# Optimization experiments

Measured on AMD Instinct MI355X. Metric: run time of the kernel, lower is better.

The kernel has to match this reference:

```python
import jax, jax.numpy as jnp
from jax import lax
import numpy as np

D_MODEL = 1024
BATCH = 4
SEQ = 8192
DEPTH = 4

GRID_W = 64
CTX_LEN = 256
N_MIXERS = 4
D_FF = -(-8 * D_MODEL // (3 * 256)) * 256
DEEPNORM_ALPHA = (2 * DEPTH) ** 0.25
DEEPNORM_BETA = (8 * DEPTH) ** -0.25
LN_EPS = 1e-5
RMS_EPS = 1e-6
ROPE_BASE = 10000.0
CHUNK = 64
NEG_INF = -1e30

RET_HEADS = 4
RET_DK = D_MODEL // RET_HEADS
RET_DV = 2 * RET_DK
NA_HEADS = 16
NA_DH = D_MODEL // NA_HEADS
NA_WIN_ROWS = 8
NA_WIN_COLS = 16
NA_QBLOCK_W = 16
NA_BAND_W = NA_QBLOCK_W + NA_WIN_COLS
MLA_HEADS = 16
MLA_NOPE = 64
MLA_ROPE = 32
MLA_V = 64
MLA_Q_LORA = 512
MLA_KV_LORA = 256
MLA_QBLOCK = 128
HG_EXPAND = 128
HG_HEADS = D_MODEL // HG_EXPAND
HG_DI = D_MODEL // HG_HEADS
HG_FDIM = HG_HEADS * HG_EXPAND


def layer_norm(x, g, b):
    xf = x.astype(jnp.float32)
    xc = xf - jnp.mean(xf, -1, keepdims=True)
    var = jnp.mean(xc * xc, -1, keepdims=True)
    return (xc * lax.rsqrt(var + LN_EPS) * g.astype(jnp.float32) + b.astype(jnp.float32)).astype(x.dtype)


def rms_norm(x, g=None):
    xf = x.astype(jnp.float32)
    y = xf * lax.rsqrt(jnp.mean(xf * xf, -1, keepdims=True) + RMS_EPS)
    if g is not None:
        y = y * g.astype(jnp.float32)
    return y.astype(x.dtype)


def modulate(h, shift, scale):
    return h * (1 + scale) + shift


def axial_rope(n_tokens, rot_dim):
    t = jnp.arange(n_tokens)
    rows = (t // GRID_W).astype(jnp.float32)
    cols = (t % GRID_W).astype(jnp.float32)
    n_freq = rot_dim // 4
    inv = ROPE_BASE ** (-jnp.arange(n_freq, dtype=jnp.float32) / n_freq)
    ang = jnp.concatenate([rows[:, None] * inv, cols[:, None] * inv], -1)
    return jnp.cos(ang)[:, None, :], jnp.sin(ang)[:, None, :]


def apply_rope(x, cos, sin):
    x1, x2 = jnp.split(x.astype(jnp.float32), 2, axis=-1)
    return jnp.concatenate([x1 * cos - x2 * sin, x1 * sin + x2 * cos], -1).astype(x.dtype)


def chunk_gla(q, k, v, log_f, s0):
    B, H, L, dk = q.shape
    dv = v.shape[-1]
    n = L // CHUNK

    def to_chunks(a):
        return a.astype(jnp.float32).reshape(B, H, n, CHUNK, a.shape[-1]).transpose(2, 0, 1, 3, 4)

    mask = jnp.tril(jnp.ones((CHUNK, CHUNK), bool))

    def step(S, inp):
        qi, ki, vi, gi = inp
        b = jnp.cumsum(gi, axis=-2)
        b_last = b[..., -1:, :]
        q_d = qi * jnp.exp(b)
        att = jnp.where(mask, jnp.einsum('bhtk,bhsk->bhts', q_d, ki * jnp.exp(-b)), 0.0)
        o = jnp.einsum('bhts,bhsv->bhtv', att, vi) + jnp.einsum('bhtk,bhkv->bhtv', q_d, S)
        S_new = jnp.exp(b_last[..., 0, :])[..., None] * S + jnp.einsum('bhsk,bhsv->bhkv', ki * jnp.exp(b_last - b), vi)
        return S_new, o

    S_fin, oc = lax.scan(step, s0, (to_chunks(q), to_chunks(k), to_chunks(v), to_chunks(log_f)))
    return oc.transpose(1, 2, 0, 3, 4).reshape(B, H, L, dv), S_fin


def bidirectional_scan(ctx_terms, lat_terms):
    qc, kcf, kcb, vc, gcf, gcb = ctx_terms
    ql, klf, klb, vl, glf, glb = lat_terms
    B, H, _, dk = qc.shape
    s0 = jnp.zeros((B, H, dk, vc.shape[-1]), jnp.float32)
    flip = lambda t: jnp.flip(t, axis=2)
    o_cf, s_cf = chunk_gla(qc, kcf, vc, gcf, s0)
    o_cb, s_cb = chunk_gla(flip(qc), flip(kcb), flip(vc), flip(gcb), s0)
    o_lf, _ = chunk_gla(ql, klf, vl, glf, s_cf)
    o_lb, _ = chunk_gla(flip(ql), flip(klb), flip(vl), flip(glb), s_cb)
    return o_cf + flip(o_cb), o_lf + flip(o_lb)


def retention_mixer(a_ctx, a_lat, w_in, decay_param, w_out, want_ctx):
    B, L, _ = a_lat.shape
    hk, hv = RET_HEADS * RET_DK, RET_HEADS * RET_DV
    log_gamma = -jnp.exp(decay_param.astype(jnp.float32))

    def project(a, rope):
        n = a.shape[1]
        q, k, v, g = jnp.split(a @ w_in, [hk, 2 * hk, 2 * hk + hv], axis=-1)
        q = q.reshape(B, n, RET_HEADS, RET_DK)
        k = k.reshape(B, n, RET_HEADS, RET_DK)
        if rope is not None:
            q, k = apply_rope(q, *rope), apply_rope(k, *rope)
        k = k * RET_DK ** -0.5
        v = v.reshape(B, n, RET_HEADS, RET_DV)
        decay = lambda lg: jnp.broadcast_to(lg[None, :, None, None], (B, RET_HEADS, n, RET_DK))
        qh, kh, vh = (t.transpose(0, 2, 1, 3) for t in (q, k, v))
        return (qh, kh, kh, vh, decay(log_gamma[0]), decay(log_gamma[1])), g

    ctx_terms, g_ctx = project(a_ctx, None)
    lat_terms, g_lat = project(a_lat, axial_rope(L, RET_DK))
    o_ctx, o_lat = bidirectional_scan(ctx_terms, lat_terms)

    def readout(o, g):
        n = o.shape[2]
        y = rms_norm(o).transpose(0, 2, 1, 3).reshape(B, n, hv).astype(g.dtype)
        return (jax.nn.silu(g) * y) @ w_out

    return (readout(o_ctx, g_ctx) if want_ctx else None), readout(o_lat, g_lat)


def neighbourhood_mixer(a_ctx, a_lat, w_qkv, rpb, w_out, want_ctx):
    B, L, _ = a_lat.shape
    Lc = a_ctx.shape[1]
    rows = L // GRID_W
    wr = min(NA_WIN_ROWS, rows)
    scale = NA_DH ** -0.5
    q, k, v = jnp.split(a_lat @ w_qkv, 3, axis=-1)
    grid = lambda t: t.reshape(B, rows, GRID_W, NA_HEADS, NA_DH)
    q, k, v = grid(q * scale), grid(k), grid(v)
    qc, kc, vc = (t.reshape(B, Lc, NA_HEADS, NA_DH) for t in jnp.split(a_ctx @ w_qkv, 3, axis=-1))

    n_cb = GRID_W // NA_QBLOCK_W
    band0 = np.clip(np.arange(n_cb) * NA_QBLOCK_W - NA_WIN_COLS // 2, 0, GRID_W - NA_BAND_W)
    kcol = band0[:, None] + np.arange(NA_BAND_W)
    qcol = np.arange(GRID_W).reshape(n_cb, NA_QBLOCK_W)
    wstart = np.clip(qcol - NA_WIN_COLS // 2, 0, GRID_W - NA_WIN_COLS)
    kc3 = kcol[:, None, :]
    col_ok = (kc3 >= wstart[..., None]) & (kc3 < wstart[..., None] + NA_WIN_COLS)
    c_idx = np.clip(kc3 - qcol[..., None] + NA_WIN_COLS - 1, 0, 2 * NA_WIN_COLS - 2)

    def row(r):
        rs = jnp.clip(r - wr // 2, 0, rows - wr)
        qr = lax.dynamic_index_in_dim(q, r, axis=1, keepdims=False).reshape(B, n_cb, NA_QBLOCK_W, NA_HEADS, NA_DH)
        kb = lax.dynamic_slice_in_dim(k, rs, wr, axis=1)[:, :, kcol]
        vb = lax.dynamic_slice_in_dim(v, rs, wr, axis=1)[:, :, kcol]
        r_idx = rs + jnp.arange(wr) - r + NA_WIN_ROWS - 1
        bias = rpb[:, r_idx[None, None, :, None], c_idx[:, :, None, :]]
        s_lat = jnp.einsum('bnqhd,brnkhd->bhnqrk', qr, kb).astype(jnp.float32) + bias[None].astype(jnp.float32)
        s_lat = jnp.where(col_ok[:, :, None, :], s_lat, NEG_INF).reshape(B, NA_HEADS, n_cb, NA_QBLOCK_W, wr * NA_BAND_W)
        s_ctx = jnp.einsum('bnqhd,bchd->bhnqc', qr, kc).astype(jnp.float32)
        p = jax.nn.softmax(jnp.concatenate([s_lat, s_ctx], -1), -1).astype(v.dtype)
        p_lat = p[..., :wr * NA_BAND_W].reshape(B, NA_HEADS, n_cb, NA_QBLOCK_W, wr, NA_BAND_W)
        o = jnp.einsum('bhnqrk,brnkhd->bnqhd', p_lat, vb) + jnp.einsum('bhnqc,bchd->bnqhd', p[..., wr * NA_BAND_W:], vc)
        return o.reshape(B, GRID_W, NA_HEADS * NA_DH)

    o_lat = lax.map(row, jnp.arange(rows)).transpose(1, 0, 2, 3).reshape(B, L, NA_HEADS * NA_DH)
    y_ctx = None
    if want_ctx:
        s = jnp.einsum('bqhd,bkhd->bhqk', qc * scale, kc).astype(jnp.float32)
        p = jax.nn.softmax(s, -1).astype(vc.dtype)
        y_ctx = jnp.einsum('bhqk,bkhd->bqhd', p, vc).reshape(B, Lc, NA_HEADS * NA_DH) @ w_out
    return y_ctx, o_lat @ w_out


def mla_mixer(a_ctx, a_lat, w_down, q_norm, kv_norm, w_uq, w_ukv, w_out, want_ctx):
    B, L, _ = a_lat.shape
    scale = (MLA_NOPE + MLA_ROPE) ** -0.5

    def project(a, rope):
        n = a.shape[1]
        cq, ckv, kr = jnp.split(a @ w_down, [MLA_Q_LORA, MLA_Q_LORA + MLA_KV_LORA], axis=-1)
        q = (rms_norm(cq, q_norm) @ w_uq).reshape(B, n, MLA_HEADS, MLA_NOPE + MLA_ROPE)
        kv = (rms_norm(ckv, kv_norm) @ w_ukv).reshape(B, n, MLA_HEADS, MLA_NOPE + MLA_V)
        q_nope, q_rope = jnp.split(q, [MLA_NOPE], axis=-1)
        k_nope, v = jnp.split(kv, [MLA_NOPE], axis=-1)
        kr = kr[:, :, None, :]
        if rope is not None:
            q_rope, kr = apply_rope(q_rope, *rope), apply_rope(kr, *rope)
        q = jnp.concatenate([q_nope, q_rope], -1) * scale
        k = jnp.concatenate([k_nope, jnp.broadcast_to(kr, (B, n, MLA_HEADS, MLA_ROPE))], -1)
        return q, k, v

    qc, kc, vc = project(a_ctx, None)
    ql, kl, vl = project(a_lat, axial_rope(L, MLA_ROPE))
    k_all = jnp.concatenate([kc, kl], axis=1)
    v_all = jnp.concatenate([vc, vl], axis=1)

    def attend(qb, keys, vals):
        s = jnp.einsum('bqhd,bkhd->bhqk', qb, keys).astype(jnp.float32)
        p = jax.nn.softmax(s, -1).astype(vals.dtype)
        return jnp.einsum('bhqk,bkhd->bqhd', p, vals)

    nb = L // MLA_QBLOCK
    qblocks = ql.reshape(B, nb, MLA_QBLOCK, MLA_HEADS, MLA_NOPE + MLA_ROPE).transpose(1, 0, 2, 3, 4)
    o = lax.map(lambda qb: attend(qb, k_all, v_all), qblocks)
    o_lat = o.transpose(1, 0, 2, 3, 4).reshape(B, L, MLA_HEADS * MLA_V)
    y_ctx = attend(qc, kc, vc).reshape(B, -1, MLA_HEADS * MLA_V) @ w_out if want_ctx else None
    return y_ctx, o_lat @ w_out


def hgrn2_mixer(a_ctx, a_lat, w_in, lower_bounds, norm_g, w_out, layer_idx, want_ctx):
    B = a_lat.shape[0]
    lb_soft = jax.nn.softmax(lower_bounds.astype(jnp.float32), axis=0)
    lb = (jnp.cumsum(lb_soft, axis=0) - lb_soft[0])[layer_idx]

    def project(a):
        n = a.shape[1]
        q, f_f, f_b, i, g = jnp.split(a @ w_in, [HG_FDIM, 2 * HG_FDIM, 3 * HG_FDIM, 3 * HG_FDIM + HG_HEADS * HG_DI], axis=-1)
        heads = lambda t, d: t.reshape(B, n, HG_HEADS, d).transpose(0, 2, 1, 3)
        q = heads(jax.nn.silu(q), HG_EXPAND) * HG_EXPAND ** -0.5

        def gate(f):
            forget = lb + (1 - lb) * jax.nn.sigmoid(f.astype(jnp.float32))
            return heads(1 - forget, HG_EXPAND), heads(jnp.log(forget), HG_EXPAND)

        kf, gf = gate(f_f)
        kb, gb = gate(f_b)
        return (q, kf, kb, heads(i, HG_DI), gf, gb), g
# ... rest of the reference not shown
```

## Files before the change

kernel.hip:

```cpp
#include <hip/hip_runtime.h>
#include <hip/hip_cooperative_groups.h>
#include <cstdio>
#include <cstdint>
namespace cg = cooperative_groups;

#define DI __device__ __forceinline__
DI int tid_() { int t = threadIdx.x; asm volatile("" : "+v"(t)); return t; }
typedef unsigned short bf16_t;
typedef short bf16x8 __attribute__((ext_vector_type(8)));
typedef short s16x4 __attribute__((ext_vector_type(4)));
typedef float f32x4 __attribute__((ext_vector_type(4)));
typedef float f32x16 __attribute__((ext_vector_type(16)));
typedef unsigned u32x4 __attribute__((ext_vector_type(4)));
typedef unsigned u32x2 __attribute__((ext_vector_type(2)));

constexpr int NTHR = 512;
constexpr int T_ALL = 33792, PB = 8448, LC = 256, LL = 8192, DM = 1024, FF = 2816;
constexpr float ALPHA = 1.681792830507429f;
constexpr float LOG2E = 1.4426950408889634f;
constexpr size_t MiB = 1048576;

struct Params {
  const float *x, *c, *ctx, *cctx, *ada_w, *ada_b, *ln_g, *ln_b, *w13, *w2;
  const float *ret_w_in, *ret_decay, *ret_w_out, *na_w_qkv, *na_rpb, *na_w_out;
  const float *mla_w_down, *mla_q_norm, *mla_kv_norm, *mla_w_uq, *mla_w_ukv, *mla_w_out;
  const float *hg_w_in, *hg_lb, *hg_norm_g, *hg_w_out;
  float* out; char* ws;
};

constexpr size_t OFF_MODS = 0;
constexpr size_t OFF_TABR = 512 * 1024;
constexpr size_t OFF_TABM = OFF_TABR + 65536;
constexpr size_t OFF_LBV = OFF_TABM + 8192;
constexpr size_t OFF_RS = OFF_LBV + 4096;
constexpr size_t OFF_BAR = 896 * 1024;
constexpr size_t OFF_HCTX = 1 * MiB;
constexpr size_t OFF_A = 5 * MiB;
constexpr size_t OFF_W0 = 71 * MiB;
constexpr size_t OFF_BIG = 104 * MiB;
constexpr size_t OFF_WR = OFF_BIG;
constexpr size_t OFF_S = 180 * MiB;
constexpr size_t WS_NEED = 512 * MiB;
constexpr size_t OFF_LNS = 510 * MiB;
constexpr size_t W0_RETIN = OFF_W0, W0_RETOUT = W0_RETIN + (size_t)6144 * 1024 * 2, W0_W13 = W0_RETOUT + (size_t)1024 * 2048 * 2, W0_W2 = W0_W13 + (size_t)5632 * 1024 * 2;
constexpr size_t SZ_W13 = (size_t)5632 * 1024 * 2, SZ_W2 = (size_t)1024 * 2816 * 2, SZ_SQ = (size_t)1024 * 1024 * 2;
constexpr size_t W1_QKV = OFF_WR, W1_OUT = W1_QKV + (size_t)3072 * 1024 * 2, W1_W13 = W1_OUT + SZ_SQ, W1_W2 = W1_W13 + SZ_W13;
constexpr size_t W2_DOWN = W1_W2 + SZ_W2, W2_UQ = W2_DOWN + (size_t)1024 * 1024 * 2, W2_UKV = W2_UQ + (size_t)1536 * 512 * 2, W2_OUT = W2_UKV + (size_t)2048 * 256 * 2, W2_W13 = W2_OUT + SZ_SQ, W2_W2 = W2_W13 + SZ_W13;
constexpr size_t W3_IN = W2_W2 + SZ_W2, W3_OUT = W3_IN + (size_t)5120 * 1024 * 2, W3_W13 = W3_OUT + SZ_SQ, W3_W2 = W3_W13 + SZ_W13, W3_END = W3_W2 + SZ_W2;
static_assert(W3_END <= OFF_S, "rest weights overflow");
static_assert(W0_W2 + SZ_W2 <= OFF_BIG, "W0 overflow");
constexpr size_t SZ_T2048 = (size_t)T_ALL * 2048 * 2, SZ_T1024 = (size_t)T_ALL * 1024 * 2;
constexpr size_t R_QK = OFF_BIG, R_V = R_QK + SZ_T2048, R_O = R_V + SZ_T2048;
static_assert(R_O + SZ_T2048 <= WS_NEED, "retention overflow");
constexpr size_t N_Q = OFF_S, N_K = N_Q + SZ_T1024, N_VT = N_K + SZ_T1024;
constexpr size_t M_D0 = OFF_S, M_Q = M_D0 + (size_t)T_ALL * 1024 * 2, M_K = M_Q + (size_t)T_ALL * 1536 * 2, M_VT = M_K + (size_t)T_ALL * 1536 * 2;
static_assert(M_VT + SZ_T1024 <= WS_NEED, "mla overflow");
constexpr size_t H_P = OFF_S;
static_assert(H_P + (size_t)T_ALL * 5120 * 2 <= WS_NEED, "hgrn overflow");
constexpr size_t F_U = OFF_S;

typedef float f32x2 __attribute__((ext_vector_type(2)));
typedef __bf16 bf16x2_t __attribute__((ext_vector_type(2)));
DI unsigned pk2(float lo, float hi) { const f32x2 v = {lo, hi}; const bf16x2_t r = __builtin_convertvector(v, bf16x2_t); return __builtin_bit_cast(unsigned, r); }
DI float bflo(unsigned u) { return __uint_as_float(u << 16); }
DI float bfhi(unsigned u) { return __uint_as_float(u & 0xffff0000u); }
DI float bf2f(bf16_t v) { return __uint_as_float(((unsigned)v) << 16); }
DI bf16_t f2bf(float x) { return (bf16_t)(pk2(x, 0.f) & 0xffffu); }
DI float siluf(float x) { return x / (1.f + __expf(-x)); }
DI f32x4 mfma16(bf16x8 a, bf16x8 b, f32x4 c) { return __builtin_amdgcn_mfma_f32_16x16x32_bf16(a, b, c, 0, 0, 0); }
DI f32x16 mfma32(bf16x8 a, bf16x8 b, f32x16 c) { return __builtin_amdgcn_mfma_f32_32x32x16_bf16(a, b, c, 0, 0, 0); }
DI bf16x8 cat44(s16x4 lo, s16x4 hi) { return __builtin_shufflevector(lo, hi, 0, 1, 2, 3, 4, 5, 6, 7); }
DI bf16x8 pack8(float a0, float a1, float a2, float a3, float a4, float a5, float a6, float a7) {
  u32x4 p; p.x = pk2(a0, a1); p.y = pk2(a2, a3); p.z = pk2(a4, a5); p.w = pk2(a6, a7); return __builtin_bit_cast(bf16x8, p);
}
DI int clampi(int v, int lo, int hi) { return v < lo ? lo : (v > hi ? hi : v); }
DI float* hrow(float* hlat, float* hctx, int t) { const int b = t / PB, p = t - b * PB; return p < LC ? hctx + (size_t)(b * LC + p) * DM : hlat + (size_t)(b * LL + p - LC) * DM; }
DI const float* hrowc(const float* hlat, const float* hctx, int t) { const int b = t / PB, p = t - b * PB; return p < LC ? hctx + (size_t)(b * LC + p) * DM : hlat + (size_t)(b * LL + p - LC) * DM; }
DI int modvec(int t) { const int b = t / PB, p = t - b * PB; return p < LC ? 4 : b; }

template <int MODE> DI int srccol(int n) {
  if (MODE == 0) return n;
  if (MODE == 1) { const int c = n >> 5, s = (n >> 4) & 1, i = n & 15; return s * FF + 16 * c + i; }
  if (MODE == 2) { if (n >= 2048) return n; const int w = n & 255, j = w >> 1, s = w & 1; return (n & ~255) + s * 128 + j; }
  if (MODE == 3) { const int h = n / 96, w = n - h * 96; if (w < 64) return n; const int wp = w - 64, j = wp >> 1, s = wp & 1; return h * 96 + 64 + s * 16 + j; }
  if (MODE == 4) { if (n < 1024) return (n >> 6) * 128 + (n & 63); const int m = n - 1024; return (m >> 6) * 128 + 64 + (m & 63); }
  if (MODE == 5) return n < 800 ? n : -1;
  return n;
}
template <int MODE> DI f32x4 cvt_load4(const float* __restrict__ row, int n) {
  if (MODE == 2 && n < 2048) { const int w = n & 255, j = w >> 1; const float* b = row + (n & ~255) + j; const f32x2 lo = *(const f32x2*)b, hi = *(const f32x2*)(b + 128); return (f32x4){lo[0], hi[0], lo[1], hi[1]}; }
  if (MODE == 3) { return (f32x4){row[srccol<3>(n)], row[srccol<3>(n + 1)], row[srccol<3>(n + 2)], row[srccol<3>(n + 3)]}; }
  const int sc = srccol<MODE>(n); if (sc < 0) return (f32x4){0.f, 0.f, 0.f, 0.f};
  return *(const f32x4*)(row + sc);
}
template <int MODE>
DI void convert_w(const float* __restrict__ src, int Nsrc, int K, bf16_t* __restrict__ dst, int Ndst, const float* __restrict__ kscale, float* ldsf) {
  const int tid = threadIdx.x, tn = Ndst / 64, tk = K / 64;
  for (int tile = blockIdx.x; tile < tn * tk; tile += gridDim.x) {
    const int n0 = (tile % tn) * 64, k0 = (tile / tn) * 64;
    __syncthreads();
#pragma unroll
    for (int i = 0; i < 2; ++i) { const int kk = (tid >> 4) + 32 * i, nn = (tid & 15) * 4;
      f32x4 v = cvt_load4<MODE>(src + (size_t)(k0 + kk) * Nsrc, n0 + nn);
      if (kscale) v = v * kscale[k0 + kk];
      float* lp = ldsf + kk * 65 + nn; lp[0] = v[0]; lp[1] = v[1]; lp[2] = v[2]; lp[3] = v[3]; }
    __syncthreads();
    { const int nn = tid >> 3, kc = tid & 7; const float* lp = ldsf + (kc * 8) * 65 + nn;
      u32x4 o; o.x = pk2(lp[0], lp[65]); o.y = pk2(lp[130], lp[195]); o.z = pk2(lp[260], lp[325]); o.w = pk2(lp[390], lp[455]);
// ... 254 lines not shown
#pragma unroll
      for (int j = 0; j < 4; ++j) acc[i][j] = (f32x4){0.f, 0.f, 0.f, 0.f};
    u32x4 ra[4], rb[2];
#pragma unroll
    for (int i = 0; i < 4; ++i) { const int c = tid + NTHR * i; ra[i] = *(const u32x4*)(Ag + (size_t)(c >> 3) * g.lda + (c & 7) * 8); }
#pragma unroll
    for (int i = 0; i < 2; ++i) { const int c = tid + NTHR * i; rb[i] = *(const u32x4*)(Wg + (size_t)(c >> 3) * g.ldw + (c & 7) * 8); }
    for (int kt = 0; kt < nk; ++kt) {
      __syncthreads();
#pragma unroll
      for (int i = 0; i < 4; ++i) { const int c = tid + NTHR * i; *(u32x4*)(As + (c >> 3) * LDT + (c & 7) * 8) = ra[i]; }
#pragma unroll
      for (int i = 0; i < 2; ++i) { const int c = tid + NTHR * i; *(u32x4*)(Bs + (c >> 3) * LDT + (c & 7) * 8) = rb[i]; }
      __syncthreads();
      if (kt + 1 < nk) { const int k0 = (kt + 1) * 64;
#pragma unroll
        for (int i = 0; i < 4; ++i) { const int c = tid + NTHR * i; ra[i] = *(const u32x4*)(Ag + (size_t)(c >> 3) * g.lda + k0 + (c & 7) * 8); }
#pragma unroll
        for (int i = 0; i < 2; ++i) { const int c = tid + NTHR * i; rb[i] = *(const u32x4*)(Wg + (size_t)(c >> 3) * g.ldw + k0 + (c & 7) * 8); } }
#pragma unroll
      for (int ks = 0; ks < 2; ++ks) {
        bf16x8 af[4], wf[4];
#pragma unroll
        for (int i = 0; i < 4; ++i) af[i] = *(const bf16x8*)(As + (wm * 64 + i * 16 + l16) * LDT + ks * 32 + g4 * 8);
#pragma unroll
        for (int j = 0; j < 4; ++j) wf[j] = *(const bf16x8*)(Bs + (wn * 64 + j * 16 + l16) * LDT + ks * 32 + g4 * 8);
#pragma unroll
        for (int i = 0; i < 4; ++i)
#pragma unroll
          for (int j = 0; j < 4; ++j) acc[i][j] = TRANS ? mfma16(af[i], wf[j], acc[i][j]) : mfma16(wf[j], af[i], acc[i][j]);
      }
    }
    const int mb = pm * 256 + wm * 64, nb = pn * 128 + wn * 64;
    if constexpr (Epi::PAIR) {
#pragma unroll
      for (int i = 0; i < 4; ++i)
#pragma unroll
        for (int j = 0; j < 2; ++j) epi.pair(mb + i * 16 + l16, (nb >> 1) + 16 * j + 4 * g4, acc[i][2 * j], acc[i][2 * j + 1]);
    } else {
#pragma unroll
      for (int i = 0; i < 4; ++i)
#pragma unroll
        for (int j = 0; j < 4; ++j) { if (TRANS) epi(mb + i * 16 + 4 * g4, nb + j * 16 + l16, acc[i][j]); else epi(mb + i * 16 + l16, nb + j * 16 + 4 * g4, acc[i][j]); }
    }
  }
}
DI void st4bf(bf16_t* p, f32x4 v) { u32x2 o; o.x = pk2(v[0], v[1]); o.y = pk2(v[2], v[3]); *(u32x2*)p = o; }
struct EpiStore { static constexpr bool PAIR = false; bf16_t* d0; bf16_t* d1; int split, ld0, ld1; float s0;
  DI void operator()(int m, int n, f32x4 v) const { if (n < split) st4bf(d0 + (size_t)m * ld0 + n, v * s0); else st4bf(d1 + (size_t)m * ld1 + (n - split), v); } };
struct EpiVT { static constexpr bool PAIR = false; bf16_t* vt; const float* rs;
  DI void operator()(int m, int n, f32x4 v) const { const int b = m / PB, pos = m - b * PB;
    if (rs) { v[0] *= rs[2 * m + 1]; v[1] *= rs[2 * m + 3]; v[2] *= rs[2 * m + 5]; v[3] *= rs[2 * m + 7]; }
    st4bf(vt + ((size_t)(b * 1024 + n)) * PB + pos, v); } };
struct EpiResid { static constexpr bool PAIR = false; const float* slat; const float* sctx; float* dlat; float* dctx; const float* gate;
  const float2* lns; const float* lg; const float* lb;
  DI void operator()(int m, int n, f32x4 v) const { const int mv = modvec(m); f32x4 hv = *(const f32x4*)(hrowc(slat, sctx, m) + n); const f32x4 gt = *(const f32x4*)(gate + (size_t)mv * 6144 + n);
    if (lns) { const float2 st = lns[m]; hv = (hv - st.x) * st.y * *(const f32x4*)(lg + n) + *(const f32x4*)(lb + n); }
    *(f32x4*)(hrow(dlat, dctx, m) + n) = ALPHA * hv + gt * v; } };
constexpr int CLD = 264;
template <class Epi>
DI void ctx_gemm(const bf16_t* __restrict__ A, const bf16_t* __restrict__ W, int K, const Epi& epi, char* lds) {
  const int tid = threadIdx.x, lane = tid & 63, w = tid >> 6, g4 = lane >> 4, l16 = lane & 15, wm = w & 3, wn = w >> 2;
  bf16_t* As = (bf16_t*)lds; bf16_t* Ws = As + 64 * CLD;
  const int nk = K / 256;
  for (int tile = blockIdx.x; tile < 256; tile += gridDim.x) {
    const int b = tile >> 6, mt = (tile >> 4) & 3, nt = tile & 15;
    const size_t row0 = (size_t)b * PB + mt * 64;
    const bf16_t* Ag = A + row0 * K; const bf16_t* Wg = W + (size_t)(nt * 64) * K;
    u32x4 ra[4], rw[4];
#pragma unroll
    for (int i = 0; i < 4; ++i) { const int c = tid + NTHR * i, r = c >> 5, kc = c & 31; ra[i] = *(const u32x4*)(Ag + (size_t)r * K + kc * 8); rw[i] = *(const u32x4*)(Wg + (size_t)r * K + kc * 8); }
    f32x4 acc[2] = {(f32x4){0.f, 0.f, 0.f, 0.f}, (f32x4){0.f, 0.f, 0.f, 0.f}};
    for (int kt = 0; kt < nk; ++kt) {
      __syncthreads();
#pragma unroll
      for (int i = 0; i < 4; ++i) { const int c = tid + NTHR * i, r = c >> 5, kc = c & 31; *(u32x4*)(As + r * CLD + kc * 8) = ra[i]; *(u32x4*)(Ws + r * CLD + kc * 8) = rw[i]; }
      __syncthreads();
      if (kt + 1 < nk) { const int k0 = (kt + 1) * 256;
#pragma unroll
        for (int i = 0; i < 4; ++i) { const int c = tid + NTHR * i, r = c >> 5, kc = c & 31; ra[i] = *(const u32x4*)(Ag + (size_t)r * K + k0 + kc * 8); rw[i] = *(const u32x4*)(Wg + (size_t)r * K + k0 + kc * 8); } }
#pragma unroll
      for (int ks = 0; ks < 8; ++ks) {
        const bf16x8 af = *(const bf16x8*)(As + (wm * 16 + l16) * CLD + ks * 32 + g4 * 8);
        const bf16x8 w0 = *(const bf16x8*)(Ws + (wn * 32 + l16) * CLD + ks * 32 + g4 * 8), w1 = *(const bf16x8*)(Ws + (wn * 32 + 16 + l16) * CLD + ks * 32 + g4 * 8);
        acc[0] = mfma16(w0, af, acc[0]); acc[1] = mfma16(w1, af, acc[1]);
      }
    }
    const int m = (int)row0 + wm * 16 + l16, n = nt * 64 + wn * 32 + 4 * g4;
    epi(m, n, acc[0]); epi(m, n + 16, acc[1]);
  }
  __syncthreads();
}
struct EpiSwiglu { static constexpr bool PAIR = true; bf16_t* u;
  DI void pair(int m, int f, f32x4 gt, f32x4 up) const { f32x4 r; r[0] = siluf(gt[0]) * up[0]; r[1] = siluf(gt[1]) * up[1]; r[2] = siluf(gt[2]) * up[2]; r[3] = siluf(gt[3]) * up[3]; st4bf(u + (size_t)m * FF + f, r); } };
struct EpiRetQK { static constexpr bool PAIR = false; bf16_t* qk; const float2* tabR;
  DI void operator()(int m, int n, f32x4 v) const { const int b = m / PB, pp = m - b * PB;
    if (pp >= LC) { const int pos = pp - LC, row = pos >> 6, col = pos & 63; const int j0 = (n & 255) >> 1;
      const int vv = j0 < 64 ? row : col; const float2 c0 = tabR[vv * 64 + (j0 & 63)], c1 = tabR[vv * 64 + ((j0 + 1) & 63)];
      const float a0 = v[0] * c0.x - v[1] * c0.y, b0 = v[0] * c0.y + v[1] * c0.x, a1 = v[2] * c1.x - v[3] * c1.y, b1 = v[2] * c1.y + v[3] * c1.x; v = (f32x4){a0, b0, a1, b1}; }
    if (n >= 1024) v = v * 0.0625f;
    st4bf(qk + (size_t)m * 2048 + n, v); } };
struct EpiHg { static constexpr bool PAIR = false; bf16_t* ph;
  DI void operator()(int m, int n, f32x4 v) const { if (n < 1024) { v[0] = siluf(v[0]); v[1] = siluf(v[1]); v[2] = siluf(v[2]); v[3] = siluf(v[3]); v = v * 0.08838834764831845f; } st4bf(ph + (size_t)m * 5120 + n, v); } };
struct EpiMlaQ { static constexpr bool PAIR = false; bf16_t* q; const float* rs; const float2* tabM;
  DI void operator()(int m, int n, f32x4 v) const { v = v * (rs[2 * m] * 0.10206207261596577f * LOG2E); const int h = n / 96, w = n - h * 96; const int b = m / PB, pp = m - b * PB;
    if (w >= 64 && pp >= LC) { const int pos = pp - LC, row = pos >> 6, col = pos & 63; const int j0 = (w - 64) >> 1; const int vv = j0 < 8 ? row : col; const float2 c0 = tabM[vv * 8 + (j0 & 7)], c1 = tabM[vv * 8 + ((j0 + 1) & 7)];
      const float a0 = v[0] * c0.x - v[1] * c0.y, b0 = v[0] * c0.y + v[1] * c0.x, a1 = v[2] * c1.x - v[3] * c1.y, b1 = v[2] * c1.y + v[3] * c1.x; v = (f32x4){a0, b0, a1, b1}; }
    st4bf(q + (size_t)m * 1536 + n, v); } };
struct EpiMlaK { static constexpr bool PAIR = false; bf16_t* k; const float* rs;
  DI void operator()(int m, int n, f32x4 v) const { v = v * rs[2 * m + 1]; st4bf(k + (size_t)m * 1536 + (n >> 6) * 96 + (n & 63), v); } };

DI void mla_stats_phase(const Params& p) {
  const bf16_t* d0 = (const bf16_t*)(p.ws + M_D0); bf16_t* km = (bf16_t*)(p.ws + M_K); float* rs = (float*)(p.ws + OFF_RS); const float2* tabM = (const float2*)(p.ws + OFF_TABM);
  const int tid = threadIdx.x, lane = tid & 63, gw = blockIdx.x * 8 + (tid >> 6), nw = gridDim.x * 8;
  for (int t = gw; t < T_ALL; t += nw) {
    const bf16_t* r = d0 + (size_t)t * 1024;
    const u32x4 a = *(const u32x4*)(r + lane * 8); const u32x2 c = *(const u32x2*)(r + 512 + lane * 4);
    float sq = bflo(a.x) * bflo(a.x) + bfhi(a.x) * bfhi(a.x) + bflo(a.y) * bflo(a.y) + bfhi(a.y) * bfhi(a.y) + bflo(a.z) * bflo(a.z) + bfhi(a.z) * bfhi(a.z) + bflo(a.w) * bflo(a.w) + bfhi(a.w) * bfhi(a.w);
    float sk = bflo(c.x) * bflo(c.x) + bfhi(c.x) * bfhi(c.x) + bflo(c.y) * bflo(c.y) + bfhi(c.y) * bfhi(c.y);
#pragma unroll
    for (int o = 1; o < 64; o <<= 1) { sq += __shfl_xor(sq, o); sk += __shfl_xor(sk, o); }
    if (lane == 0) { rs[2 * t] = rsqrtf(sq * (1.f / 512.f) + 1e-6f); rs[2 * t + 1] = rsqrtf(sk * (1.f / 256.f) + 1e-6f); }
    if (lane < 16) { const int j = lane; float x1 = bf2f(r[768 + j]), x2 = bf2f(r[768 + 16 + j]); const int b = t / PB, pp = t - b * PB;
      if (pp >= LC) { const int pos = pp - LC, row = pos >> 6, col = pos & 63; const float2 cs = tabM[(j < 8 ? row : col) * 8 + (j & 7)]; const float o1 = x1 * cs.x - x2 * cs.y, o2 = x1 * cs.y + x2 * cs.x; x1 = o1; x2 = o2; }
      const unsigned pr = pk2(x1, x2);
#pragma unroll
      for (int h = 0; h < 16; ++h) *(unsigned*)(km + (size_t)t * 1536 + h * 96 + 64 + 2 * j) = pr; }
  }
}

constexpr int KLD = 104, VLD = 72;
DI void mla_attn_phase(const Params& p, char* lds) {
  const bf16_t* Qm = (const bf16_t*)(p.ws + M_Q); const bf16_t* Km = (const bf16_t*)(p.ws + M_K); const bf16_t* vT = (const bf16_t*)(p.ws + M_VT); bf16_t* o = (bf16_t*)(p.ws + OFF_A);
  const int tid = threadIdx.x, lane = tid & 63, w = tid >> 6, c = lane & 31, hh = lane >> 5;
  constexpr int KB = 64 * KLD, VB = 64 * VLD;
  bf16_t* Ks = (bf16_t*)lds; bf16_t* Vs = Ks + 3 * KB;
  for (int item = blockIdx.x; item < 2048 + 64; item += gridDim.x) {
    int b, h, qbase, nkt;
    if (item < 2048) { b = item >> 9; h = (item >> 5) & 15; qbase = LC + (item & 31) * 256; nkt = 132; } else { const int it = item - 2048; b = it >> 4; h = it & 15; qbase = 0; nkt = 4; }
    const size_t tokbase = (size_t)b * PB;
    const bf16_t* qp = Qm + (tokbase + qbase + w * 32 + c) * 1536 + h * 96 + hh * 8;
    bf16x8 qf[6];
#pragma unroll
    for (int ks = 0; ks < 6; ++ks) qf[ks] = *(const bf16x8*)(qp + ks * 16);
    const bf16_t* kg = Km + tokbase * 1536 + h * 96; const bf16_t* vg = vT + (size_t)(b * 16 + h) * 64 * PB;
    const int kr0 = tid / 12, kc0 = tid - kr0 * 12, e1 = tid + NTHR, kr1 = e1 / 12, kc1 = e1 - kr1 * 12; const bool k1ok = e1 < 768; const int vd = tid >> 3, vc = tid & 7;
    u32x4 rk0, rk1 = (u32x4){0, 0, 0, 0}, rv;
    auto gload = [&](int t) { const size_t key0 = (size_t)t * 64;
      rk0 = *(const u32x4*)(kg + (key0 + kr0) * 1536 + kc0 * 8); if (k1ok) rk1 = *(const u32x4*)(kg + (key0 + kr1) * 1536 + kc1 * 8); rv = *(const u32x4*)(vg + (size_t)vd * PB + key0 + vc * 8); };
    auto lstore = [&](int buf) { bf16_t* Kn = Ks + buf * KB; bf16_t* Vn = Vs + buf * VB;
      *(u32x4*)(Kn + kr0 * KLD + kc0 * 8) = rk0; if (k1ok) *(u32x4*)(Kn + kr1 * KLD + kc1 * 8) = rk1; *(u32x4*)(Vn + vd * VLD + vc * 8) = rv; };
    f32x16 oacc[2];
#pragma unroll
    for (int i = 0; i < 16; ++i) { oacc[0][i] = 0.f; oacc[1][i] = 0.f; }
    float mrow = -1e30f, lsum = 0.f;
    auto qk = [&](int buf, f32x16 (&s)[2]) { const bf16_t* Kc = Ks + buf * KB;
#pragma unroll
      for (int j = 0; j < 2; ++j) {
#pragma unroll
        for (int i = 0; i < 16; ++i) s[j][i] = 0.f;
#pragma unroll
        for (int ks = 0; ks < 6; ++ks) { const bf16x8 kf = *(const bf16x8*)(Kc + (32 * j + c) * KLD + ks * 16 + hh * 8); s[j] = mfma32(kf, qf[ks], s[j]); }
      } };
    auto smpv = [&](int buf, f32x16 (&s)[2]) { const bf16_t* Vc = Vs + buf * VB;
      float mx = s[0][0];
#pragma unroll
      for (int j = 0; j < 2; ++j)
#pragma unroll
        for (int i = 0; i < 16; ++i) mx = fmaxf(mx, s[j][i]);
      if (__builtin_amdgcn_ballot_w64(mx > mrow + 8.f) != 0ull) {
        mx = fmaxf(mx, __shfl_xor(mx, 32));
        const float mnew = fmaxf(mrow, mx), alpha = __builtin_amdgcn_exp2f(mrow - mnew); mrow = mnew;
        lsum *= alpha;
#pragma unroll
        for (int i = 0; i < 16; ++i) { oacc[0][i] *= alpha; oacc[1][i] *= alpha; }
      }
// ... 402 lines not shown
            __builtin_amdgcn_fence(__ATOMIC_RELEASE, "agent");
            asm volatile("s_waitcnt vmcnt(0)" ::: "memory");
            const unsigned og = xb_add(&bar[XB_TOP], 1u);
            const unsigned tg = og / nx;
            if (og + 1u == (tg + 1u) * nx) xb_add(&bar[XB_TOPGEN], 1u);
            else XB_SPIN(xb_ld(&bar[XB_TOPGEN]) == tg, bar);
            __builtin_amdgcn_fence(__ATOMIC_ACQUIRE, "agent");
            xb_add(&bar[XB_XGEN(b.x)], 1u);
            asm volatile("s_waitcnt vmcnt(0)" ::: "memory");
        } else {
            XB_SPIN(xb_ld(&bar[XB_XGEN(b.x)]) == gen, bar);
            __builtin_amdgcn_fence(__ATOMIC_ACQUIRE, "agent");
            asm volatile("s_waitcnt vmcnt(0)" ::: "memory");
        }
    }
    __syncthreads();
}

constexpr int LDS_BYTES0 = ScanLds<256>::TOTAL > pg8::STAGE_BYTES ? ScanLds<256>::TOTAL : pg8::STAGE_BYTES;
constexpr int LDS_BYTES = LDS_BYTES0 > NA_LDS ? LDS_BYTES0 : NA_LDS;
static_assert(LDS_BYTES <= 163840, "LDS");
static_assert(LDS_BYTES >= (256 + 128) * LDT * 2 && LDS_BYTES >= 3 * 64 * (KLD + VLD) * 2 && LDS_BYTES >= (5120 + 8 * 5 * 64) * 4, "LDS phases");

DI void ffn_and_ln(const Params& p, const XcdBarrier& xb, char* lds, int layer, const bf16_t* w13, const bf16_t* w2) {
  const float* mods = (const float*)(p.ws + OFF_MODS); float* hctx = (float*)(p.ws + OFF_HCTX); bf16_t* a = (bf16_t*)(p.ws + OFF_A); bf16_t* U = (bf16_t*)(p.ws + F_U);
  { EpiSwiglu e{U}; big_gemm(a, w13, T_ALL, 5632, 1024, e, lds, layer == 3); }
  xcd_barrier(xb);
  { EpiResid e{p.out, hctx, p.out, hctx, mods + (size_t)layer * 5 * 6144 + 5 * 1024, (const float2*)(p.ws + OFF_LNS), p.ln_g + (size_t)(layer * 2) * 1024, p.ln_b + (size_t)(layer * 2) * 1024}; big_gemm(U, w2, T_ALL, 1024, FF, e, lds, 1); if (layer < 3) ctx_gemm(U, w2, FF, e, lds); }
  xcd_barrier(xb);
  ln_phase(p, layer, 1, layer < 3 ? layer + 1 : 3, 0, layer == 3);
  xcd_barrier(xb);
}

__global__ void __launch_bounds__(NTHR) mega(Params p) {
  __shared__ __attribute__((aligned(16))) char lds[LDS_BYTES];
  cg::grid_group grid = cg::this_grid();
  __shared__ uint4 xb_words;
  if (threadIdx.x == 0) xb_words = make_uint4(0u, 0u, 0u, 0u);
  __syncthreads();
  const XcdBarrier xb = xcd_barrier_post((unsigned*)(p.ws + OFF_BAR), (volatile LAS unsigned*)&xb_words);
  float* ldsf = (float*)lds;
  const float* mods = (const float*)(p.ws + OFF_MODS); float* hctx = (float*)(p.ws + OFF_HCTX); bf16_t* a = (bf16_t*)(p.ws + OFF_A);
  const float2* tabR = (const float2*)(p.ws + OFF_TABR); const float2* tabM = (const float2*)(p.ws + OFF_TABM); float* rs = (float*)(p.ws + OFF_RS);
  ada_phase(p, ldsf);
  tables_phase(p);
  convert_w<2>(p.ret_w_in, 6144, 1024, (bf16_t*)(p.ws + W0_RETIN), 6144, nullptr, ldsf);
  convert_w<0>(p.ret_w_out, 1024, 2048, (bf16_t*)(p.ws + W0_RETOUT), 1024, nullptr, ldsf);
  convert_w<1>(p.w13, 5632, 1024, (bf16_t*)(p.ws + W0_W13), 5632, nullptr, ldsf);
  convert_w<0>(p.w2, 1024, FF, (bf16_t*)(p.ws + W0_W2), 1024, nullptr, ldsf);
  grid.sync();
  modulate_phase(p, p.x, p.ctx, 0);
  xcd_barrier(xb);
  { const bf16_t* wi = (const bf16_t*)(p.ws + W0_RETIN);
    { EpiRetQK e{(bf16_t*)(p.ws + R_QK), tabR}; big_gemm(a, wi, T_ALL, 2048, 1024, e, lds); }
    { EpiStore e{(bf16_t*)(p.ws + R_V), (bf16_t*)(p.ws + R_V), 1 << 30, 2048, 2048, 1.f}; big_gemm(a, wi + (size_t)2048 * 1024, T_ALL, 2048, 1024, e, lds); }
    xcd_barrier(xb);
    scan_phase<256, false, 64>(p, lds);
    xcd_barrier(xb);
    { EpiStore e{(bf16_t*)(p.ws + R_QK), (bf16_t*)(p.ws + R_QK), 1 << 30, 2048, 2048, 1.f}; big_gemm(a, wi + (size_t)4096 * 1024, T_ALL, 2048, 1024, e, lds); }
    xcd_barrier(xb);
    ret_readout_phase(p);
    xcd_barrier(xb);
    { EpiResid e{p.x, p.ctx, p.out, hctx, mods + 2 * 1024, nullptr, nullptr, nullptr}; big_gemm((const bf16_t*)(p.ws + R_O), (const bf16_t*)(p.ws + W0_RETOUT), T_ALL, 1024, 2048, e, lds, 1); ctx_gemm((const bf16_t*)(p.ws + R_O), (const bf16_t*)(p.ws + W0_RETOUT), 2048, e, lds); }
    xcd_barrier(xb);
    ln_phase(p, 0, 0, 0, 3, false);
    convert_w<0>(p.na_w_qkv, 3072, 1024, (bf16_t*)(p.ws + W1_QKV), 3072, nullptr, ldsf);
    convert_w<0>(p.na_w_out, 1024, 1024, (bf16_t*)(p.ws + W1_OUT), 1024, nullptr, ldsf);
    convert_w<1>(p.w13 + (size_t)1 * 1024 * 5632, 5632, 1024, (bf16_t*)(p.ws + W1_W13), 5632, nullptr, ldsf);
    convert_w<0>(p.w2 + (size_t)1 * FF * 1024, 1024, FF, (bf16_t*)(p.ws + W1_W2), 1024, nullptr, ldsf);
    convert_w<5>(p.mla_w_down, 800, 1024, (bf16_t*)(p.ws + W2_DOWN), 1024, nullptr, ldsf);
    convert_w<3>(p.mla_w_uq, 1536, 512, (bf16_t*)(p.ws + W2_UQ), 1536, p.mla_q_norm, ldsf);
    convert_w<4>(p.mla_w_ukv, 2048, 256, (bf16_t*)(p.ws + W2_UKV), 2048, p.mla_kv_norm, ldsf);
    convert_w<0>(p.mla_w_out, 1024, 1024, (bf16_t*)(p.ws + W2_OUT), 1024, nullptr, ldsf);
    convert_w<1>(p.w13 + (size_t)2 * 1024 * 5632, 5632, 1024, (bf16_t*)(p.ws + W2_W13), 5632, nullptr, ldsf);
    convert_w<0>(p.w2 + (size_t)2 * FF * 1024, 1024, FF, (bf16_t*)(p.ws + W2_W2), 1024, nullptr, ldsf);
    convert_w<0>(p.hg_w_in, 5120, 1024, (bf16_t*)(p.ws + W3_IN), 5120, nullptr, ldsf);
    convert_w<0>(p.hg_w_out, 1024, 1024, (bf16_t*)(p.ws + W3_OUT), 1024, nullptr, ldsf);
    convert_w<1>(p.w13 + (size_t)3 * 1024 * 5632, 5632, 1024, (bf16_t*)(p.ws + W3_W13), 5632, nullptr, ldsf);
    convert_w<0>(p.w2 + (size_t)3 * FF * 1024, 1024, FF, (bf16_t*)(p.ws + W3_W2), 1024, nullptr, ldsf);
    xcd_barrier(xb);
    ffn_and_ln(p, xb, lds, 0, (const bf16_t*)(p.ws + W0_W13), (const bf16_t*)(p.ws + W0_W2));
  }
  { const bf16_t* wq = (const bf16_t*)(p.ws + W1_QKV);
    { EpiStore e{(bf16_t*)(p.ws + N_Q), (bf16_t*)(p.ws + N_K), 1024, 1024, 1024, 0.125f}; big_gemm(a, wq, T_ALL, 2048, 1024, e, lds); }
    { GemmArgs g{a, 1024, wq + (size_t)2048 * 1024, 1024, T_ALL, 1024, 1024}; EpiVT e{(bf16_t*)(p.ws + N_VT), nullptr}; gemm_phase<true>(g, e, lds); }
    xcd_barrier(xb);
    na_attn_phase(p, lds);
    xcd_barrier(xb);
    { EpiResid e{p.out, hctx, p.out, hctx, mods + (size_t)1 * 5 * 6144 + 2 * 1024, (const float2*)(p.ws + OFF_LNS), p.ln_g + (size_t)(0 * 2 + 1) * 1024, p.ln_b + (size_t)(0 * 2 + 1) * 1024}; big_gemm(a, (const bf16_t*)(p.ws + W1_OUT), T_ALL, 1024, 1024, e, lds, 1); ctx_gemm(a, (const bf16_t*)(p.ws + W1_OUT), 1024, e, lds); }
    xcd_barrier(xb);
    ln_phase(p, 1, 0, 1, 3, false);
    xcd_barrier(xb);
    ffn_and_ln(p, xb, lds, 1, (const bf16_t*)(p.ws + W1_W13), (const bf16_t*)(p.ws + W1_W2));
  }
  { const bf16_t* d0 = (const bf16_t*)(p.ws + M_D0);
    { EpiStore e{(bf16_t*)(p.ws + M_D0), (bf16_t*)(p.ws + M_D0), 1 << 30, 1024, 1024, 1.f}; big_gemm(a, (const bf16_t*)(p.ws + W2_DOWN), T_ALL, 1024, 1024, e, lds); }
    xcd_barrier(xb);
    mla_stats_phase(p);
    xcd_barrier(xb);
    { GemmArgs g{d0, 1024, (const bf16_t*)(p.ws + W2_UQ), 512, T_ALL, 1536, 512}; EpiMlaQ e{(bf16_t*)(p.ws + M_Q), rs, tabM}; gemm_phase<false>(g, e, lds); }
    { GemmArgs g{d0 + 512, 1024, (const bf16_t*)(p.ws + W2_UKV), 256, T_ALL, 1024, 256}; EpiMlaK e{(bf16_t*)(p.ws + M_K), rs}; gemm_phase<false>(g, e, lds); }
    { GemmArgs g{d0 + 512, 1024, (const bf16_t*)(p.ws + W2_UKV) + (size_t)1024 * 256, 256, T_ALL, 1024, 256}; EpiVT e{(bf16_t*)(p.ws + M_VT), rs}; gemm_phase<true>(g, e, lds); }
    xcd_barrier(xb);
    mla_attn_phase(p, lds);
    xcd_barrier(xb);
    { EpiResid e{p.out, hctx, p.out, hctx, mods + (size_t)2 * 5 * 6144 + 2 * 1024, (const float2*)(p.ws + OFF_LNS), p.ln_g + (size_t)(1 * 2 + 1) * 1024, p.ln_b + (size_t)(1 * 2 + 1) * 1024}; big_gemm(a, (const bf16_t*)(p.ws + W2_OUT), T_ALL, 1024, 1024, e, lds, 1); ctx_gemm(a, (const bf16_t*)(p.ws + W2_OUT), 1024, e, lds); }
    xcd_barrier(xb);
    ln_phase(p, 2, 0, 2, 3, false);
    xcd_barrier(xb);
    ffn_and_ln(p, xb, lds, 2, (const bf16_t*)(p.ws + W2_W13), (const bf16_t*)(p.ws + W2_W2));
  }
  { { EpiHg e{(bf16_t*)(p.ws + H_P)}; big_gemm(a, (const bf16_t*)(p.ws + W3_IN), T_ALL, 5120, 1024, e, lds); }
    xcd_barrier(xb);
    scan_phase<128, true, 32>(p, lds);
    xcd_barrier(xb);
    hg_readout_phase(p);
    xcd_barrier(xb);
    { EpiResid e{p.out, hctx, p.out, hctx, mods + (size_t)3 * 5 * 6144 + 2 * 1024, (const float2*)(p.ws + OFF_LNS), p.ln_g + (size_t)(2 * 2 + 1) * 1024, p.ln_b + (size_t)(2 * 2 + 1) * 1024}; big_gemm(a, (const bf16_t*)(p.ws + W3_OUT), T_ALL, 1024, 1024, e, lds, 1); }
    xcd_barrier(xb);
    ln_phase(p, 3, 0, 3, 3, false);
    xcd_barrier(xb);
    ffn_and_ln(p, xb, lds, 3, (const bf16_t*)(p.ws + W3_W13), (const bf16_t*)(p.ws + W3_W2));
  }
}

extern "C" void kernel_launch(void* const* d_in, const int* in_sizes, int n_in, void* d_out, int out_size, void* d_ws, size_t ws_size, hipStream_t stream) {
  static int grid_blocks = 0;
  if (!grid_blocks) {
    int dev = 0, cus = 0, per_cu = 0;
    (void)hipGetDevice(&dev);
    (void)hipDeviceGetAttribute(&cus, hipDeviceAttributeMultiprocessorCount, dev);
    (void)hipOccupancyMaxActiveBlocksPerMultiprocessor(&per_cu, mega, NTHR, 0);
    if (per_cu != 1) per_cu = 1;
    grid_blocks = cus * per_cu;
  }
  if (ws_size < WS_NEED) { fprintf(stderr, "workspace too small: %zu\n", ws_size); return; }
  Params p{};
  const float** f = (const float**)&p;
  for (int i = 0; i < 26; ++i) f[i] = (const float*)d_in[i];
  p.out = (float*)d_out; p.ws = (char*)d_ws;
  (void)hipMemsetAsync((char*)d_ws + OFF_BAR, 0, XCD_BAR_WORDS * 4, stream);
  void* args[] = {&p};
  hipError_t e = hipLaunchCooperativeKernel((void*)mega, dim3(grid_blocks), dim3(NTHR), args, 0, stream);
  if (e != hipSuccess) fprintf(stderr, "cooperative launch failed: %s (grid %d)\n", hipGetErrorString(e), grid_blocks);
}
```

Baseline: 8.585 ms.

## Route more projections through latent-only big_gemm plus ctx_gemm and split MLA down output

Retention, neighbourhood-attention and MLA projection GEMMs now use big_gemm in latent-only mode (the extra argument 1), with context rows handled by a generalized ctx_gemm that accepts N. This is meant to skip padded or wasted context-tile work. The MLA down-projection epilogue writes cq, ckv and the rope key into separate compact buffers, so the up-projection GEMMs read dense, narrow rows. ctx_gemm gains double-buffered register prefetch two k-steps ahead. New transposed-V epilogues use scalar strided stores, which may coalesce worse than the old path.

After: 8.457 ms. About the same (-1.5%).

```diff
diff --git a/kernel.hip b/kernel.hip
--- a/kernel.hip
+++ b/kernel.hip
@@ -53,7 +53,7 @@
 constexpr size_t R_QK = OFF_BIG, R_V = R_QK + SZ_T2048, R_O = R_V + SZ_T2048;
 static_assert(R_O + SZ_T2048 <= WS_NEED, "retention overflow");
 constexpr size_t N_Q = OFF_S, N_K = N_Q + SZ_T1024, N_VT = N_K + SZ_T1024;
-constexpr size_t M_D0 = OFF_S, M_Q = M_D0 + (size_t)T_ALL * 1024 * 2, M_K = M_Q + (size_t)T_ALL * 1536 * 2, M_VT = M_K + (size_t)T_ALL * 1536 * 2;
+constexpr size_t M_D0 = OFF_S, M_CKV = M_D0 + (size_t)T_ALL * 512 * 2, M_KR = M_CKV + (size_t)T_ALL * 256 * 2, M_Q = M_D0 + (size_t)T_ALL * 1024 * 2, M_K = M_Q + (size_t)T_ALL * 1536 * 2, M_VT = M_K + (size_t)T_ALL * 1536 * 2;
 static_assert(M_VT + SZ_T1024 <= WS_NEED, "mla overflow");
 constexpr size_t H_P = OFF_S;
 static_assert(H_P + (size_t)T_ALL * 5120 * 2 <= WS_NEED, "hgrn overflow");
@@ -414,6 +414,11 @@
   DI void operator()(int m, int n, f32x4 v) const { const int b = m / PB, pos = m - b * PB;
     if (rs) { v[0] *= rs[2 * m + 1]; v[1] *= rs[2 * m + 3]; v[2] *= rs[2 * m + 5]; v[3] *= rs[2 * m + 7]; }
     st4bf(vt + ((size_t)(b * 1024 + n)) * PB + pos, v); } };
+struct EpiVTn { static constexpr bool PAIR = false; bf16_t* vt; const float* rs;
+  DI void operator()(int m, int n, f32x4 v) const { const int b = m / PB, pos = m - b * PB; if (rs) v = v * rs[2 * m + 1];
+    bf16_t* q = vt + (size_t)(b * 1024 + n) * PB + pos; q[0] = f2bf(v[0]); q[PB] = f2bf(v[1]); q[2 * (size_t)PB] = f2bf(v[2]); q[3 * (size_t)PB] = f2bf(v[3]); } };
+struct EpiD0 { static constexpr bool PAIR = false; bf16_t* cq; bf16_t* ckv; bf16_t* kr;
+  DI void operator()(int m, int n, f32x4 v) const { if (n < 512) st4bf(cq + (size_t)m * 512 + n, v); else if (n < 768) st4bf(ckv + (size_t)m * 256 + (n - 512), v); else if (n < 800) st4bf(kr + (size_t)m * 32 + (n - 768), v); } };
 struct EpiResid { static constexpr bool PAIR = false; const float* slat; const float* sctx; float* dlat; float* dctx; const float* gate;
   const float2* lns; const float* lg; const float* lb;
   DI void operator()(int m, int n, f32x4 v) const { const int mv = modvec(m); f32x4 hv = *(const f32x4*)(hrowc(slat, sctx, m) + n); const f32x4 gt = *(const f32x4*)(gate + (size_t)mv * 6144 + n);
@@ -421,33 +426,33 @@
     *(f32x4*)(hrow(dlat, dctx, m) + n) = ALPHA * hv + gt * v; } };
 constexpr int CLD = 264;
 template <class Epi>
-DI void ctx_gemm(const bf16_t* __restrict__ A, const bf16_t* __restrict__ W, int K, const Epi& epi, char* lds) {
+DI void ctx_gemm(const bf16_t* __restrict__ A, const bf16_t* __restrict__ W, int K, const Epi& epi, char* lds, int N = 1024) {
   const int tid = threadIdx.x, lane = tid & 63, w = tid >> 6, g4 = lane >> 4, l16 = lane & 15, wm = w & 3, wn = w >> 2;
   bf16_t* As = (bf16_t*)lds; bf16_t* Ws = As + 64 * CLD;
-  const int nk = K / 256;
-  for (int tile = blockIdx.x; tile < 256; tile += gridDim.x) {
-    const int b = tile >> 6, mt = (tile >> 4) & 3, nt = tile & 15;
+  const int nk = K / 256, per = N / 64;
+  for (int tile = blockIdx.x; tile < 16 * per; tile += gridDim.x) {
+    const int nt = tile % per, rem = tile / per, mt = rem & 3, b = rem >> 2;
     const size_t row0 = (size_t)b * PB + mt * 64;
     const bf16_t* Ag = A + row0 * K; const bf16_t* Wg = W + (size_t)(nt * 64) * K;
-    u32x4 ra[4], rw[4];
-#pragma unroll
-    for (int i = 0; i < 4; ++i) { const int c = tid + NTHR * i, r = c >> 5, kc = c & 31; ra[i] = *(const u32x4*)(Ag + (size_t)r * K + kc * 8); rw[i] = *(const u32x4*)(Wg + (size_t)r * K + kc * 8); }
+    u32x4 ra[4], rw[4], ra2[4], rw2[4];
+    auto gl = [&](int kt, u32x4 (&xa)[4], u32x4 (&xw)[4]) { const int k0 = kt * 256;
+#pragma unroll
+      for (int i = 0; i < 4; ++i) { const int c = tid + NTHR * i, r = c >> 5, kc = c & 31; xa[i] = *(const u32x4*)(Ag + (size_t)r * K + k0 + kc * 8); xw[i] = *(const u32x4*)(Wg + (size_t)r * K + k0 + kc * 8); } };
     f32x4 acc[2] = {(f32x4){0.f, 0.f, 0.f, 0.f}, (f32x4){0.f, 0.f, 0.f, 0.f}};
-    for (int kt = 0; kt < nk; ++kt) {
-      __syncthreads();
-#pragma unroll
-      for (int i = 0; i < 4; ++i) { const int c = tid + NTHR * i, r = c >> 5, kc = c & 31; *(u32x4*)(As + r * CLD + kc * 8) = ra[i]; *(u32x4*)(Ws + r * CLD + kc * 8) = rw[i]; }
-      __syncthreads();
-      if (kt + 1 < nk) { const int k0 = (kt + 1) * 256;
-#pragma unroll
-        for (int i = 0; i < 4; ++i) { const int c = tid + NTHR * i, r = c >> 5, kc = c & 31; ra[i] = *(const u32x4*)(Ag + (size_t)r * K + k0 + kc * 8); rw[i] = *(const u32x4*)(Wg + (size_t)r * K + k0 + kc * 8); } }
+    auto stepk = [&](int kt, u32x4 (&xa)[4], u32x4 (&xw)[4]) {
+      __syncthreads();
+#pragma unroll
+      for (int i = 0; i < 4; ++i) { const int c = tid + NTHR * i, r = c >> 5, kc = c & 31; *(u32x4*)(As + r * CLD + kc * 8) = xa[i]; *(u32x4*)(Ws + r * CLD + kc * 8) = xw[i]; }
+      __syncthreads();
+      if (kt + 2 < nk) gl(kt + 2, xa, xw);
 #pragma unroll
       for (int ks = 0; ks < 8; ++ks) {
         const bf16x8 af = *(const bf16x8*)(As + (wm * 16 + l16) * CLD + ks * 32 + g4 * 8);
         const bf16x8 w0 = *(const bf16x8*)(Ws + (wn * 32 + l16) * CLD + ks * 32 + g4 * 8), w1 = *(const bf16x8*)(Ws + (wn * 32 + 16 + l16) * CLD + ks * 32 + g4 * 8);
         acc[0] = mfma16(w0, af, acc[0]); acc[1] = mfma16(w1, af, acc[1]);
-      }
-    }
+      } };
+    gl(0, ra, rw); if (nk > 1) gl(1, ra2, rw2);
+    for (int kt = 0; kt < nk; kt += 2) { stepk(kt, ra, rw); if (kt + 1 < nk) stepk(kt + 1, ra2, rw2); }
     const int m = (int)row0 + wm * 16 + l16, n = nt * 64 + wn * 32 + 4 * g4;
     epi(m, n, acc[0]); epi(m, n + 16, acc[1]);
   }
@@ -473,17 +478,17 @@
   DI void operator()(int m, int n, f32x4 v) const { v = v * rs[2 * m + 1]; st4bf(k + (size_t)m * 1536 + (n >> 6) * 96 + (n & 63), v); } };
 
 DI void mla_stats_phase(const Params& p) {
-  const bf16_t* d0 = (const bf16_t*)(p.ws + M_D0); bf16_t* km = (bf16_t*)(p.ws + M_K); float* rs = (float*)(p.ws + OFF_RS); const float2* tabM = (const float2*)(p.ws + OFF_TABM);
+  const bf16_t* cqb = (const bf16_t*)(p.ws + M_D0); const bf16_t* ckvb = (const bf16_t*)(p.ws + M_CKV); const bf16_t* krb = (const bf16_t*)(p.ws + M_KR); bf16_t* km = (bf16_t*)(p.ws + M_K); float* rs = (float*)(p.ws + OFF_RS); const float2* tabM = (const float2*)(p.ws + OFF_TABM);
   const int tid = threadIdx.x, lane = tid & 63, gw = blockIdx.x * 8 + (tid >> 6), nw = gridDim.x * 8;
   for (int t = gw; t < T_ALL; t += nw) {
-    const bf16_t* r = d0 + (size_t)t * 1024;
-    const u32x4 a = *(const u32x4*)(r + lane * 8); const u32x2 c = *(const u32x2*)(r + 512 + lane * 4);
+    const bf16_t* r = krb + (size_t)t * 32;
+    const u32x4 a = *(const u32x4*)(cqb + (size_t)t * 512 + lane * 8); const u32x2 c = *(const u32x2*)(ckvb + (size_t)t * 256 + lane * 4);
     float sq = bflo(a.x) * bflo(a.x) + bfhi(a.x) * bfhi(a.x) + bflo(a.y) * bflo(a.y) + bfhi(a.y) * bfhi(a.y) + bflo(a.z) * bflo(a.z) + bfhi(a.z) * bfhi(a.z) + bflo(a.w) * bflo(a.w) + bfhi(a.w) * bfhi(a.w);
     float sk = bflo(c.x) * bflo(c.x) + bfhi(c.x) * bfhi(c.x) + bflo(c.y) * bflo(c.y) + bfhi(c.y) * bfhi(c.y);
 #pragma unroll
     for (int o = 1; o < 64; o <<= 1) { sq += __shfl_xor(sq, o); sk += __shfl_xor(sk, o); }
     if (lane == 0) { rs[2 * t] = rsqrtf(sq * (1.f / 512.f) + 1e-6f); rs[2 * t + 1] = rsqrtf(sk * (1.f / 256.f) + 1e-6f); }
-    if (lane < 16) { const int j = lane; float x1 = bf2f(r[768 + j]), x2 = bf2f(r[768 + 16 + j]); const int b = t / PB, pp = t - b * PB;
+    if (lane < 16) { const int j = lane; float x1 = bf2f(r[j]), x2 = bf2f(r[16 + j]); const int b = t / PB, pp = t - b * PB;
       if (pp >= LC) { const int pos = pp - LC, row = pos >> 6, col = pos & 63; const float2 cs = tabM[(j < 8 ? row : col) * 8 + (j & 7)]; const float o1 = x1 * cs.x - x2 * cs.y, o2 = x1 * cs.y + x2 * cs.x; x1 = o1; x2 = o2; }
       const unsigned pr = pk2(x1, x2);
 #pragma unroll
@@ -992,12 +997,12 @@
   modulate_phase(p, p.x, p.ctx, 0);
   xcd_barrier(xb);
   { const bf16_t* wi = (const bf16_t*)(p.ws + W0_RETIN);
-    { EpiRetQK e{(bf16_t*)(p.ws + R_QK), tabR}; big_gemm(a, wi, T_ALL, 2048, 1024, e, lds); }
-    { EpiStore e{(bf16_t*)(p.ws + R_V), (bf16_t*)(p.ws + R_V), 1 << 30, 2048, 2048, 1.f}; big_gemm(a, wi + (size_t)2048 * 1024, T_ALL, 2048, 1024, e, lds); }
+    { EpiRetQK e{(bf16_t*)(p.ws + R_QK), tabR}; big_gemm(a, wi, T_ALL, 2048, 1024, e, lds, 1); ctx_gemm(a, wi, 1024, e, lds, 2048); }
+    { EpiStore e{(bf16_t*)(p.ws + R_V), (bf16_t*)(p.ws + R_V), 1 << 30, 2048, 2048, 1.f}; big_gemm(a, wi + (size_t)2048 * 1024, T_ALL, 2048, 1024, e, lds, 1); ctx_gemm(a, wi + (size_t)2048 * 1024, 1024, e, lds, 2048); }
     xcd_barrier(xb);
     scan_phase<256, false, 64>(p, lds);
     xcd_barrier(xb);
-    { EpiStore e{(bf16_t*)(p.ws + R_QK), (bf16_t*)(p.ws + R_QK), 1 << 30, 2048, 2048, 1.f}; big_gemm(a, wi + (size_t)4096 * 1024, T_ALL, 2048, 1024, e, lds); }
+    { EpiStore e{(bf16_t*)(p.ws + R_QK), (bf16_t*)(p.ws + R_QK), 1 << 30, 2048, 2048, 1.f}; big_gemm(a, wi + (size_t)4096 * 1024, T_ALL, 2048, 1024, e, lds, 1); ctx_gemm(a, wi + (size_t)4096 * 1024, 1024, e, lds, 2048); }
     xcd_barrier(xb);
     ret_readout_phase(p);
     xcd_barrier(xb);
@@ -1022,8 +1027,8 @@
     ffn_and_ln(p, xb, lds, 0, (const bf16_t*)(p.ws + W0_W13), (const bf16_t*)(p.ws + W0_W2));
   }
   { const bf16_t* wq = (const bf16_t*)(p.ws + W1_QKV);
-    { EpiStore e{(bf16_t*)(p.ws + N_Q), (bf16_t*)(p.ws + N_K), 1024, 1024, 1024, 0.125f}; big_gemm(a, wq, T_ALL, 2048, 1024, e, lds); }
-    { GemmArgs g{a, 1024, wq + (size_t)2048 * 1024, 1024, T_ALL, 1024, 1024}; EpiVT e{(bf16_t*)(p.ws + N_VT), nullptr}; gemm_phase<true>(g, e, lds); }
+    { EpiStore e{(bf16_t*)(p.ws + N_Q), (bf16_t*)(p.ws + N_K), 1024, 1024, 1024, 0.125f}; big_gemm(a, wq, T_ALL, 2048, 1024, e, lds, 1); ctx_gemm(a, wq, 1024, e, lds, 2048); }
+    { EpiVTn e{(bf16_t*)(p.ws + N_VT), nullptr}; big_gemm(a, wq + (size_t)2048 * 1024, T_ALL, 1024, 1024, e, lds, 1); ctx_gemm(a, wq + (size_t)2048 * 1024, 1024, e, lds); }
     xcd_barrier(xb);
     na_attn_phase(p, lds);
     xcd_barrier(xb);
@@ -1034,13 +1039,13 @@
     ffn_and_ln(p, xb, lds, 1, (const bf16_t*)(p.ws + W1_W13), (const bf16_t*)(p.ws + W1_W2));
   }
   { const bf16_t* d0 = (const bf16_t*)(p.ws + M_D0);
-    { EpiStore e{(bf16_t*)(p.ws + M_D0), (bf16_t*)(p.ws + M_D0), 1 << 30, 1024, 1024, 1.f}; big_gemm(a, (const bf16_t*)(p.ws + W2_DOWN), T_ALL, 1024, 1024, e, lds); }
+    { EpiD0 e{(bf16_t*)(p.ws + M_D0), (bf16_t*)(p.ws + M_CKV), (bf16_t*)(p.ws + M_KR)}; big_gemm(a, (const bf16_t*)(p.ws + W2_DOWN), T_ALL, 1024, 1024, e, lds, 1); ctx_gemm(a, (const bf16_t*)(p.ws + W2_DOWN), 1024, e, lds); }
     xcd_barrier(xb);
     mla_stats_phase(p);
     xcd_barrier(xb);
-    { GemmArgs g{d0, 1024, (const bf16_t*)(p.ws + W2_UQ), 512, T_ALL, 1536, 512}; EpiMlaQ e{(bf16_t*)(p.ws + M_Q), rs, tabM}; gemm_phase<false>(g, e, lds); }
-    { GemmArgs g{d0 + 512, 1024, (const bf16_t*)(p.ws + W2_UKV), 256, T_ALL, 1024, 256}; EpiMlaK e{(bf16_t*)(p.ws + M_K), rs}; gemm_phase<false>(g, e, lds); }
-    { GemmArgs g{d0 + 512, 1024, (const bf16_t*)(p.ws + W2_UKV) + (size_t)1024 * 256, 256, T_ALL, 1024, 256}; EpiVT e{(bf16_t*)(p.ws + M_VT), rs}; gemm_phase<true>(g, e, lds); }
+    { EpiMlaQ e{(bf16_t*)(p.ws + M_Q), rs, tabM}; big_gemm(d0, (const bf16_t*)(p.ws + W2_UQ), T_ALL, 1536, 512, e, lds, 1); ctx_gemm(d0, (const bf16_t*)(p.ws + W2_UQ), 512, e, lds, 1536); }
+    { GemmArgs g{(const bf16_t*)(p.ws + M_CKV), 256, (const bf16_t*)(p.ws + W2_UKV), 256, T_ALL, 1024, 256}; EpiMlaK e{(bf16_t*)(p.ws + M_K), rs}; gemm_phase<false>(g, e, lds); }
+    { EpiVTn e{(bf16_t*)(p.ws + M_VT), rs}; big_gemm((const bf16_t*)(p.ws + M_CKV), (const bf16_t*)(p.ws + W2_UKV) + (size_t)1024 * 256, T_ALL, 1024, 256, e, lds, 1); ctx_gemm((const bf16_t*)(p.ws + M_CKV), (const bf16_t*)(p.ws + W2_UKV) + (size_t)1024 * 256, 256, e, lds); }
     xcd_barrier(xb);
     mla_attn_phase(p, lds);
     xcd_barrier(xb);
```
